# Kernel optimization log

Measured on AMD Instinct MI355X. Metric: run time of the kernel, lower is better.

Reference implementation:

```python
"""Hybrid bidirectional encoder layer (Hymba-style parallel head groups).

One combined input projection feeds two token-mixer head groups that read the
same residual-stream input:
  A) grouped-query attention (8 query heads / 2 kv heads, head_dim 64) with
     per-head RMS-normalised q/k and 2-D axial rotary positions over a
     (ROWS x GRID_W) token grid, bidirectional, swept in 128-query blocks;
  B) bidirectional HGRN2 gated linear recurrence with state expansion
     (4 heads, 128x128 state per head), forget gate with learned per-layer
     lower bound, chunkwise form, forward + backward scans summed.
Each branch carries its own SiLU gate path (Mamba-style widening) from the
combined projection. Branch outputs are concatenated over head groups and
passed through one output projection. DeepNorm post-norm residual:
  x <- LayerNorm(alpha * x + sublayer(x)).

Inputs:  x (BATCH, SEQ, D_MODEL) float32 plus stacked per-layer weights.
Output:  (BATCH, SEQ, D_MODEL).
"""
import jax, jax.numpy as jnp
from jax import lax
import numpy as np

D_MODEL = 1024
BATCH = 8
SEQ = 4096
DEPTH = 1

GRID_W = 64
MIX_WIDTH = 1024
ATTN_WIDTH = 512
HEAD_DIM = 64
N_Q_HEADS = ATTN_WIDTH // HEAD_DIM
N_KV_HEADS = 2
KV_WIDTH = N_KV_HEADS * HEAD_DIM
AXIS_DIM = HEAD_DIM // 2
ROPE_THETA = 10000.0
Q_BLOCK = 128
HG_WIDTH = 512
HG_EXPAND = 128
HG_HEADS = HG_WIDTH // HG_EXPAND
HG_CHUNK = 64
RMS_EPS = 1e-6
LN_EPS = 1e-5
DEEPNORM_ALPHA = (2 * DEPTH) ** 0.25
DEEPNORM_BETA = (8 * DEPTH) ** -0.25
IN_SIZES = (ATTN_WIDTH, KV_WIDTH, KV_WIDTH, ATTN_WIDTH,
            HG_WIDTH, HG_WIDTH, HG_WIDTH, HG_WIDTH, HG_WIDTH)
IN_WIDTH = sum(IN_SIZES)


def rms_norm(x, w):
    xf = x.astype(jnp.float32)
    y = xf * lax.rsqrt(jnp.mean(xf * xf, axis=-1, keepdims=True) + RMS_EPS)
    return y * w.astype(jnp.float32)


def layer_norm(x, w, b):
    xf = x.astype(jnp.float32)
    mu = jnp.mean(xf, axis=-1, keepdims=True)
    xc = xf - mu
    var = jnp.mean(xc * xc, axis=-1, keepdims=True)
    return xc * lax.rsqrt(var + LN_EPS) * w.astype(jnp.float32) + b.astype(jnp.float32)


def axial_rope_tables(seq_len):
    rows = seq_len // GRID_W
    row = jnp.repeat(jnp.arange(rows, dtype=jnp.int32), GRID_W).astype(jnp.float32)
    col = jnp.tile(jnp.arange(GRID_W, dtype=jnp.int32), rows).astype(jnp.float32)
    inv = ROPE_THETA ** (-jnp.arange(0, AXIS_DIM, 2, dtype=jnp.float32) / AXIS_DIM)
    ang_r = row[:, None] * inv[None, :]
    ang_c = col[:, None] * inv[None, :]
    return jnp.cos(ang_r), jnp.sin(ang_r), jnp.cos(ang_c), jnp.sin(ang_c)


def _rotate(x, cos, sin):
    x1, x2 = jnp.split(x, 2, axis=-1)
    c = cos[:, None, :]
    s = sin[:, None, :]
    return jnp.concatenate([x1 * c - x2 * s, x2 * c + x1 * s], axis=-1)


def axial_rope(x, tabs):
    cos_r, sin_r, cos_c, sin_c = tabs
    x_row, x_col = jnp.split(x, 2, axis=-1)
    return jnp.concatenate([_rotate(x_row, cos_r, sin_r), _rotate(x_col, cos_c, sin_c)], axis=-1)


def block_attention(q, k, v):
    B, S = q.shape[0], q.shape[1]
    nb = S // Q_BLOCK
    G = N_Q_HEADS // N_KV_HEADS
    qb = q.reshape(B, nb, Q_BLOCK, N_KV_HEADS, G, HEAD_DIM).transpose(1, 0, 2, 3, 4, 5)
    scale = HEAD_DIM ** -0.5

    def one_block(qblk):
        s = jnp.einsum('bqhgd,bkhd->bhgqk', qblk, k).astype(jnp.float32) * scale
        p = jax.nn.softmax(s, axis=-1).astype(v.dtype)
        return jnp.einsum('bhgqk,bkhd->bqhgd', p, v)

    o = lax.map(one_block, qb)
    return o.transpose(1, 0, 2, 3, 4, 5).reshape(B, S, N_Q_HEADS * HEAD_DIM)


def hgrn2_chunk_scan(q, logf, i):
    B, T, H, K = q.shape
    V = i.shape[-1]
    N = T // HG_CHUNK
    q = q.reshape(B, N, HG_CHUNK, H, K)
    logf = logf.reshape(B, N, HG_CHUNK, H, K)
    i = i.reshape(B, N, HG_CHUNK, H, V)
    k = -jnp.expm1(logf)
    b = jnp.cumsum(logf, axis=2)
    b_last = b[:, :, -1:]
    b_mid = b[:, :, HG_CHUNK // 2:HG_CHUNK // 2 + 1]
    qm = q * jnp.exp(b - b_mid)
    km = k * jnp.exp(b_mid - b)
    A = jnp.einsum('bnthk,bnshk->bnhts', qm, km)
    tril = jnp.tril(jnp.ones((HG_CHUNK, HG_CHUNK), dtype=bool))
    A = jnp.where(tril, A, 0.0)
    o_intra = jnp.einsum('bnhts,bnshv->bnthv', A, i)
    U = jnp.einsum('bnshk,bnshv->bnhkv', k * jnp.exp(b_last - b), i)
    decay = jnp.exp(b_last[:, :, 0])

    def step(S, inp):
        d, u = inp
        return d[..., None] * S + u, S

    S0 = jnp.zeros((B, H, K, V), jnp.float32)
    _, S_prev = lax.scan(step, S0, (decay.swapaxes(0, 1), U.swapaxes(0, 1)))
    o_inter = jnp.einsum('bnthk,nbhkv->bnthv', q * jnp.exp(b), S_prev)
    return (o_intra + o_inter).reshape(B, T, H, V)


def hgrn2_bidirectional(q, i, z_fwd, z_bwd, lb):
    B, S = q.shape[0], q.shape[1]
    heads = lambda a: a.astype(jnp.float32).reshape(B, S, HG_HEADS, HG_EXPAND)
    qh = heads(jax.nn.silu(q.astype(jnp.float32))) * (HG_EXPAND ** -0.5)
    ih = heads(i)
    lbh = lb.reshape(2, HG_HEADS, HG_EXPAND)
    logf_f = jnp.log(lbh[0] + (1.0 - lbh[0]) * jax.nn.sigmoid(heads(z_fwd)))
    logf_b = jnp.log(lbh[1] + (1.0 - lbh[1]) * jax.nn.sigmoid(heads(z_bwd)))
    o_f = hgrn2_chunk_scan(qh, logf_f, ih)
    o_b = hgrn2_chunk_scan(qh[:, ::-1], logf_b[:, ::-1], ih[:, ::-1])[:, ::-1]
    return o_f + o_b


def setup_inputs(seed: int = 0) -> dict:
    key = jax.random.key(seed)
    ks = jax.random.split(key, 12)
    f32 = jnp.float32
    x = jax.random.normal(ks[0], (BATCH, SEQ, D_MODEL), f32)
    col_scale = jnp.concatenate([
        jnp.full((s,), DEEPNORM_BETA if idx in (2, 5) else 1.0, f32)
        for idx, s in enumerate(IN_SIZES)])
    w_in = jax.random.normal(ks[1], (DEPTH, D_MODEL, IN_WIDTH), f32) * (D_MODEL ** -0.5) * col_scale
    q_norm_w = 1.0 + 0.02 * jax.random.normal(ks[2], (DEPTH, HEAD_DIM), f32)
    k_norm_w = 1.0 + 0.02 * jax.random.normal(ks[3], (DEPTH, HEAD_DIM), f32)
    attn_norm_w = 1.0 + 0.02 * jax.random.normal(ks[4], (DEPTH, ATTN_WIDTH), f32)
    hg_lb_logits = 0.1 * jax.random.normal(ks[5], (2, DEPTH + 1, HG_WIDTH), f32)
    hg_norm_w = 1.0 + 0.02 * jax.random.normal(ks[6], (DEPTH, HG_EXPAND), f32)
    w_out = jax.random.normal(ks[7], (DEPTH, MIX_WIDTH, D_MODEL), f32) * (MIX_WIDTH ** -0.5) * DEEPNORM_BETA
    ln_w = 1.0 + 0.02 * jax.random.normal(ks[8], (DEPTH, D_MODEL), f32)
    ln_b = 0.02 * jax.random.normal(ks[9], (DEPTH, D_MODEL), f32)
    return {"x": x, "w_in": w_in, "q_norm_w": q_norm_w, "k_norm_w": k_norm_w,
            "attn_norm_w": attn_norm_w, "hg_lb_logits": hg_lb_logits, "hg_norm_w": hg_norm_w,
            "w_out": w_out, "ln_w": ln_w, "ln_b": ln_b}


def reference(x, w_in, q_norm_w, k_norm_w, attn_norm_w, hg_lb_logits, hg_norm_w, w_out, ln_w, ln_b):
    B, S = x.shape[0], x.shape[1]
    dt = x.dtype
    tabs = axial_rope_tables(S)
    lb_all = jnp.cumsum(jax.nn.softmax(hg_lb_logits.astype(jnp.float32), axis=1), axis=1)
    splits = [int(v) for v in np.cumsum(IN_SIZES)[:-1]]
    for l in range(DEPTH):
        proj = jnp.einsum('bsd,de->bse', x, w_in[l])
        aq, ak, av, ag, hq, hi, hff, hfb, hg = jnp.split(proj, splits, axis=-1)
        q = rms_norm(aq.reshape(B, S, N_Q_HEADS, HEAD_DIM), q_norm_w[l])
        k = rms_norm(ak.reshape(B, S, N_KV_HEADS, HEAD_DIM), k_norm_w[l])
        q = axial_rope(q, tabs).astype(dt)
        k = axial_rope(k, tabs).astype(dt)
        v = av.reshape(B, S, N_KV_HEADS, HEAD_DIM)
        attn = block_attention(q, k, v)
        attn_branch = rms_norm(attn, attn_norm_w[l]) * jax.nn.silu(ag.astype(jnp.float32))
        o = hgrn2_bidirectional(hq, hi, hff, hfb, lb_all[:, l, :])
        o = rms_norm(o, hg_norm_w[l]).reshape(B, S, HG_WIDTH)
        hg_branch = o * jax.nn.silu(hg.astype(jnp.float32))
        mix = jnp.concatenate([attn_branch, hg_branch], axis=-1).astype(dt)
        y = jnp.einsum('bse,ed->bsd', mix, w_out[l])
        x = layer_norm(DEEPNORM_ALPHA * x + y, ln_w[l], ln_b[l]).astype(dt)
    return x
```

## Files before the change

### kernel.hip

```cpp
#include <hip/hip_runtime.h>
#include <hip/hip_cooperative_groups.h>
#include <stdint.h>
#include <stdio.h>

namespace cg = cooperative_groups;

#ifndef ONE_LAUNCH
#define ONE_LAUNCH 1
#endif
#ifndef PROBE_P1
#define PROBE_P1 0
#endif
#ifndef PROBE_HG
#define PROBE_HG 0
#endif
#ifndef PROBE_AT
#define PROBE_AT 0
#endif
#ifndef PROBE_P3
#define PROBE_P3 0
#endif

typedef __attribute__((ext_vector_type(8))) short bf16x8;
typedef __attribute__((ext_vector_type(4))) short s16x4;
// ... 104 lines not shown
      const int pos = i >> 4, j = i & 15;
      const float inv = powf(10000.f, -(float)(2 * j) / 32.f);
      const float ang = (float)pos * inv;
      p.rope[i] = make_float2(cosf(ang), sinf(ang));
    } else {
      const int ii = i - 1024, dir = ii >> 9, wcol = ii & 511;
      const float l0 = p.lb_logits[(dir * 2 + 0) * 512 + wcol], l1 = p.lb_logits[(dir * 2 + 1) * 512 + wcol];
      const float mx = fmaxf(l0, l1);
      const float e0 = expf(l0 - mx), e1 = expf(l1 - mx);
      p.lbv[ii] = e0 / (e0 + e1);
    }
  }
}

constexpr int GP = 72;
constexpr int GEMM_LDS = 2 * 2 * 128 * GP * 2;

DI void gemm_mainloop(const u16* __restrict__ A, const u16* __restrict__ B, int n0, int m0, char* smem, f32x16 (&acc)[2][2]) {
  const int tid = threadIdx.x, lane = tid & 63, w = __builtin_amdgcn_readfirstlane(tid >> 6);
  const int wn = w & 1, wm = w >> 1;
  const int lc = tid & 7, lr = tid >> 3;
  u16* sm = (u16*)smem;
  const u16* gA = A + (size_t)(n0 + lr) * 1024 + lc * 8;
  const u16* gB = B + (size_t)(m0 + lr) * 1024 + lc * 8;
#pragma unroll
  for (int a = 0; a < 2; ++a)
#pragma unroll
    for (int b = 0; b < 2; ++b)
#pragma unroll
      for (int i = 0; i < 16; ++i) acc[a][b][i] = 0.f;
// ... 51 lines not shown
        *(u32x4*)(sm + (0 * 128 + lr + 32 * j) * GP + lc * 8) = ra0[j];
        *(u32x4*)(sm + (1 * 128 + lr + 32 * j) * GP + lc * 8) = rb0[j];
      }
    }
    __syncthreads();
  }
#undef GEMM_COMPUTE
}

struct XMap { int xcc, rank, nloc; };
__device__ void phase1(const Params& p, char* smem, int bid, int nblk, const XMap xm) {
  const int lane = threadIdx.x & 63, w = threadIdx.x >> 6;
  const int wn = w & 1, wm = w >> 1;
  const int r0 = lane & 31, h0 = lane >> 5;
  const int ntiles = xm.xcc >= 0 ? 960 : (MTOK / 128) * 30;
  for (int tile = xm.xcc >= 0 ? xm.rank : bid; tile < ntiles; tile += xm.xcc >= 0 ? xm.nloc : nblk) {
    int mt, nt;
    if (xm.xcc >= 0) {
      int ml;
      if (tile < 768) { const int g = tile >> 8, rem = tile & 255, c = rem >> 6, q = rem & 63; ml = c * 8 + (q >> 3); nt = g * 8 + (q & 7); }
      else { const int t2 = tile - 768, c = t2 / 48, q = t2 % 48; ml = c * 8 + q / 6; nt = 24 + q % 6; }
      mt = xm.xcc * 32 + ml;
    } else { mt = tile / 30; nt = tile % 30; }
    f32x16 acc[2][2];
    gemm_mainloop(p.winT, p.xb, nt * 128, mt * 128, smem, acc);
    int r = r0, h = h0;
    asm volatile("" : "+v"(r), "+v"(h));
    const int mbase = mt * 128 + wm * 64;
    if (nt <= 4) {
      const bool isq = nt < 4;
      const int head = isq ? nt * 2 + wn : wn;
      const float* nw = isq ? p.q_norm_w : p.k_norm_w;
      const float sc = isq ? Q_PRESCALE : 1.0f;
#pragma unroll
      for (int b = 0; b < 2; ++b) {
        const int m = mbase + b * 32 + r;
        const int bi = m >> 12, s = m & 4095;
        const int rp = s >> 6, cp = s & 63;
        float ss = 0.f;
#pragma unroll
        for (int a = 0; a < 2; ++a)
#pragma unroll
          for (int i = 0; i < 16; ++i) ss += acc[a][b][i] * acc[a][b][i];
        ss += __shfl_xor(ss, 32);
        const float rstd = rsqrtf(ss * (1.f / 64.f) + 1e-6f);
        u16* dst0 = isq ? p.q + ((size_t)(bi * 8 + head) * SEQ + s) * 64 : p.k + ((size_t)(bi * 2 + head) * SEQ + s) * 64;
#pragma unroll
        for (int a = 0; a < 2; ++a) {
          const int pos = a == 0 ? rp : cp;
          float y[16], o[16];
#pragma unroll
          for (int i = 0; i < 16; ++i) y[i] = acc[a][b][i] * rstd * nw[a * 32 + crow(i, h)];
#pragma unroll
          for (int i = 0; i < 8; ++i) {
            const float2 cs = p.rope[pos * 16 + crow(i, h)];
            o[i] = (y[i] * cs.x - y[i + 8] * cs.y) * sc;
            o[i + 8] = (y[i + 8] * cs.x + y[i] * cs.y) * sc;
          }
#pragma unroll
          for (int g = 0; g < 4; ++g) {
            uint2 v; v.x = pack2(o[4 * g], o[4 * g + 1]); v.y = pack2(o[4 * g + 2], o[4 * g + 3]);
            *(uint2*)(dst0 + a * 32 + 8 * g + 4 * h) = v;
          }
        }
      }
    } else if (nt == 5) {
#pragma unroll
      for (int b = 0; b < 2; ++b) {
        const int m = mbase + b * 32 + r;
        const int bi = m >> 12, s = m & 4095;
        u16* dst0 = p.vT + ((size_t)(bi * 2 + wn) * 64) * SEQ + s;
#pragma unroll
        for (int a = 0; a < 2; ++a)
#pragma unroll
          for (int i = 0; i < 16; ++i) dst0[(size_t)(a * 32 + crow(i, h)) * SEQ] = f2bf(acc[a][b][i]);
      }
    } else {
      const int gi = (nt - 6) >> 2;
      const int cb = ((nt - 6) & 3) * 128 + wn * 64;
#pragma unroll
      for (int b = 0; b < 2; ++b) {
        const size_t m = mbase + b * 32 + r;
#pragma unroll
        for (int a = 0; a < 2; ++a)
#pragma unroll
          for (int g = 0; g < 4; ++g) {
            const int c = cb + a * 32 + 8 * g + 4 * h;
            float v[4];
#pragma unroll
            for (int e = 0; e < 4; ++e) v[e] = acc[a][b][4 * g + e];
            if (gi == 3 || gi == 4) {
              const float4 lb = *(const float4*)(p.lbv + (gi - 3) * 512 + c);
              float4 o;
              o.x = __logf(lb.x + (1.f - lb.x) * __builtin_amdgcn_rcpf(1.f + __expf(-v[0])));
              o.y = __logf(lb.y + (1.f - lb.y) * __builtin_amdgcn_rcpf(1.f + __expf(-v[1])));
              o.z = __logf(lb.z + (1.f - lb.z) * __builtin_amdgcn_rcpf(1.f + __expf(-v[2])));
              o.w = __logf(lb.w + (1.f - lb.w) * __builtin_amdgcn_rcpf(1.f + __expf(-v[3])));
              uint2 oh; oh.x = pack2h(o.x, o.y); oh.y = pack2h(o.z, o.w);
              *(uint2*)((gi == 3 ? p.lff : p.lfb) + m * 512 + c) = oh;
            } else {
              u16* dst = gi == 0 ? p.ga : gi == 1 ? p.hq : gi == 2 ? p.hi : p.gh;
              if (gi == 0 || gi == 5) {
#pragma unroll
                for (int e = 0; e < 4; ++e) v[e] = silu_f(v[e]);
              } else if (gi == 1) {
#pragma unroll
                for (int e = 0; e < 4; ++e) v[e] = silu_f(v[e]) * HQ_SCALE;
              }
              uint2 o; o.x = pack2(v[0], v[1]); o.y = pack2(v[2], v[3]);
              *(uint2*)(dst + m * 512 + c) = o;
            }
          }
      }
    }
  }
}


constexpr int AP = 72;
constexpr int ATT_LDS = 2 * 2 * 64 * AP * 2;
DI float fast_exp2(float x) { return __builtin_amdgcn_exp2f(x); }

__device__ void attn_item(const Params& p, char* smem, int item) {
  const int tid = threadIdx.x, lane = tid & 63, w = tid >> 6, r = lane & 31, h = lane >> 5;
  const int qb = item & 31, head = (item >> 5) & 7, bi = item >> 8;
  const int kvh = head >> 2;
  const int q0 = qb * 128 + w * 32;
  u16* sm = (u16*)smem;
  bf16x8 qf[4];
  {
    const u16* qp = p.q + ((size_t)(bi * 8 + head) * SEQ + q0 + r) * 64 + h * 8;
#pragma unroll
    for (int ks = 0; ks < 4; ++ks) qf[ks] = *(const bf16x8*)(qp + ks * 16);
  }
  const int lc = tid & 7, lr = tid >> 3;
  const u16* kg = p.k + (size_t)(bi * 2 + kvh) * SEQ * 64 + (size_t)lr * 64 + lc * 8;
  const u16* vg = p.vT + (size_t)(bi * 2 + kvh) * 64 * SEQ + (size_t)lr * SEQ + lc * 8;
  const int kw = lr * AP + lc * 8;
  const int vw = lr * AP + (lc >> 1) * 16 + (lc & 1) * 4;
  u32x4 rk[2], rv[2];
#pragma unroll
  for (int j = 0; j < 2; ++j) { rk[j] = *(const u32x4*)(kg + (size_t)j * 32 * 64); rv[j] = *(const u32x4*)(vg + (size_t)j * 32 * SEQ); }
  __syncthreads();
#pragma unroll
  for (int j = 0; j < 2; ++j) {
    *(u32x4*)(sm + kw + j * 32 * AP) = rk[j];
    u16* vd = sm + 64 * AP + vw + j * 32 * AP;
    *(u32x2*)(vd) = rv[j].xy; *(u32x2*)(vd + 8) = rv[j].zw;
  }
  __syncthreads();
  f32x16 o[2];
#pragma unroll
  for (int dt = 0; dt < 2; ++dt)
#pragma unroll
    for (int i = 0; i < 16; ++i) o[dt][i] = 0.f;
  float mrun = -INFINITY, lsum = 0.f;
  for (int t = 0; t < 64; ++t) {
    const int st = t & 1;
    if (t + 1 < 64) {
#pragma unroll
      for (int j = 0; j < 2; ++j) {
        rk[j] = *(const u32x4*)(kg + (size_t)((t + 1) * 64 + j * 32) * 64);
        rv[j] = *(const u32x4*)(vg + (size_t)j * 32 * SEQ + (t + 1) * 64);
      }
    }
    const u16* sK = sm + (st * 2 + 0) * 64 * AP;
    const u16* sV = sm + (st * 2 + 1) * 64 * AP;
    f32x16 sc[2];
#pragma unroll
    for (int kt2 = 0; kt2 < 2; ++kt2) {
#pragma unroll
      for (int i = 0; i < 16; ++i) sc[kt2][i] = 0.f;
#pragma unroll
      for (int ks = 0; ks < 4; ++ks) {
        const bf16x8 kf = *(const bf16x8*)(sK + (kt2 * 32 + r) * AP + ks * 16 + h * 8);
        sc[kt2] = MFMA32(kf, qf[ks], sc[kt2]);
      }
    }
    float mx = sc[0][0];
#pragma unroll
    for (int i = 1; i < 16; ++i) mx = fmaxf(mx, sc[0][i]);
#pragma unroll
    for (int i = 0; i < 16; ++i) mx = fmaxf(mx, sc[1][i]);
    mx = fmaxf(mx, __shfl_xor(mx, 32));
    if (__any(mx > mrun)) {
      const float mn = fmaxf(mrun, mx);
      const float al = fast_exp2(mrun - mn);
      lsum *= al;
#pragma unroll
      for (int dt = 0; dt < 2; ++dt)
#pragma unroll
        for (int i = 0; i < 16; ++i) o[dt][i] *= al;
      mrun = mn;
    }
#pragma unroll
    for (int kt2 = 0; kt2 < 2; ++kt2)
#pragma unroll
      for (int i = 0; i < 16; ++i) { const float e = fast_exp2(sc[kt2][i] - mrun); sc[kt2][i] = e; lsum += e; }
#pragma unroll
    for (int s2 = 0; s2 < 4; ++s2) {
      u32x4 pk;
      pk.x = pack2(sc[s2 >> 1][8 * (s2 & 1) + 0], sc[s2 >> 1][8 * (s2 & 1) + 1]);
      pk.y = pack2(sc[s2 >> 1][8 * (s2 & 1) + 2], sc[s2 >> 1][8 * (s2 & 1) + 3]);
      pk.z = pack2(sc[s2 >> 1][8 * (s2 & 1) + 4], sc[s2 >> 1][8 * (s2 & 1) + 5]);
      pk.w = pack2(sc[s2 >> 1][8 * (s2 & 1) + 6], sc[s2 >> 1][8 * (s2 & 1) + 7]);
      const bf16x8 pf = __builtin_bit_cast(bf16x8, pk);
#pragma unroll
      for (int dt = 0; dt < 2; ++dt) {
        const bf16x8 vf = *(const bf16x8*)(sV + (dt * 32 + r) * AP + s2 * 16 + h * 8);
        o[dt] = MFMA32(vf, pf, o[dt]);
      }
    }
    if (t + 1 < 64) {
      const int ns = st ^ 1;
#pragma unroll
      for (int j = 0; j < 2; ++j) {
        *(u32x4*)(sm + (ns * 2 + 0) * 64 * AP + kw + j * 32 * AP) = rk[j];
        u16* vd = sm + (ns * 2 + 1) * 64 * AP + vw + j * 32 * AP;
        *(u32x2*)(vd) = rv[j].xy; *(u32x2*)(vd + 8) = rv[j].zw;
      }
    }
    __syncthreads();
  }
  lsum += __shfl_xor(lsum, 32);
  const float il = 1.f / lsum;
  u16* op = p.attn + ((size_t)bi * SEQ + q0 + r) * 512 + head * 64 + 4 * h;
#pragma unroll
  for (int dt = 0; dt < 2; ++dt)
#pragma unroll
    for (int g = 0; g < 4; ++g) {
      u32x2 v; v.x = pack2(o[dt][4 * g] * il, o[dt][4 * g + 1] * il); v.y = pack2(o[dt][4 * g + 2] * il, o[dt][4 * g + 3] * il);
      *(u32x2*)(op + dt * 32 + 8 * g) = v;
    }
}


constexpr int HQP = 136;
constexpr int HSP = 72;
constexpr int H_QM = 0;
constexpr int H_KM = H_QM + 64 * HQP * 2;
constexpr int H_KUT = H_KM + 64 * HQP * 2;
constexpr int H_IT = H_KUT + 128 * HSP * 2;
constexpr int H_F32 = H_IT + 128 * HSP * 2;
constexpr int HG_LDS = H_F32 + 7 * 128 * 4;

__device__ void hgrn_item(const Params& p, char* smem, int item) {
  const int tid = threadIdx.x, lane = tid & 63, w = __builtin_amdgcn_readfirstlane(tid >> 6), r = lane & 31, h = lane >> 5;
  const int dir = item & 1, hh = (item >> 1) & 3, bi = item >> 3;
  u16* QM = (u16*)(smem + H_QM);
  u16* KM = (u16*)(smem + H_KM);
// ... 4 lines not shown
  float* first2 = tot + 512;
  float* emid = tot + 640;
  float* dec = tot + 768;
  const u16* lf = dir ? p.lfb : p.lff;
  u16* og = dir ? p.ob : p.of;
  const int kp = lane;
  const int k16 = (2 * kp) & 15, grp = k16 >> 2;
  const int pk0 = ((2 * kp) & ~15) | ((grp == 1 ? 2 : grp == 2 ? 1 : grp) << 2) | ((2 * kp) & 3);
  const int tp = tid & 31, vc = (tid >> 5) * 16;
  f32x16 S[4];
#pragma unroll
  for (int a = 0; a < 4; ++a)
#pragma unroll
    for (int i = 0; i < 16; ++i) S[a][i] = 0.f;
  const size_t colb = (size_t)hh * 128;
  uint32_t lgv[16], qv[16];
#define HG_LOAD(C)                                                                                   \
  {                                                                                                  \
    const int s0_ = dir ? SEQ - 64 * ((C) + 1) : 64 * (C);                                           \
    const size_t tb_ = (size_t)bi * SEQ + s0_;                                                       \
    _Pragma("unroll") for (int e = 0; e < 16; ++e) {                                                 \
      const int tau = 16 * w + e;                                                                    \
      const size_t tok = tb_ + (dir ? 63 - tau : tau);                                               \
      lgv[e] = *(const uint32_t*)((const char*)(lf + tok * 512 + colb) + (unsigned)(kp * 4));        \
      qv[e] = *(const uint32_t*)((const char*)(p.hq + tok * 512 + colb) + (unsigned)(kp * 4));       \
    }                                                                                                \
  }
  HG_LOAD(0)
  __syncthreads();
  for (int c = 0; c < 64; ++c) {
    const int s0 = dir ? SEQ - 64 * (c + 1) : 64 * c;
    const size_t tb = (size_t)bi * SEQ + s0;
    const size_t tok0 = tb + (dir ? 63 - 2 * tp : 2 * tp), tok1 = tb + (dir ? 62 - 2 * tp : 2 * tp + 1);
    const u32x4 ia0 = *(const u32x4*)(p.hi + tok0 * 512 + colb + vc), ia1 = *(const u32x4*)(p.hi + tok0 * 512 + colb + vc + 8);
    const u32x4 ib0 = *(const u32x4*)(p.hi + tok1 * 512 + colb + vc), ib1 = *(const u32x4*)(p.hi + tok1 * 512 + colb + vc + 8);
    {
      float2 run = make_float2(0.f, 0.f);
#pragma unroll
      for (int e = 0; e < 16; ++e) { run.x += h2f_lo(lgv[e]); run.y += h2f_hi(lgv[e]); }
      *(float2*)(tot + w * 128 + 2 * kp) = run;
      if (w == 2) *(float2*)(first2 + 2 * kp) = make_float2(h2f_lo(lgv[0]), h2f_hi(lgv[0]));
    }
    __syncthreads();
    {
      const float2 t0 = *(const float2*)(tot + 2 * kp), t1 = *(const float2*)(tot + 128 + 2 * kp);
// ... 35 lines not shown
        *(float2*)(emid + 2 * kp) = make_float2(__expf(bmid.x), __expf(bmid.y));
        *(float2*)(dec + 2 * kp) = make_float2(__expf(blast.x), __expf(blast.y));
      }
    }
    {
      uint32_t* d = (uint32_t*)(IT + vc * HSP + 2 * tp);
#pragma unroll
      for (int j = 0; j < 4; ++j) {
        d[(2 * j) * (HSP / 2)] = (ia0[j] & 0xffffu) | (ib0[j] << 16);
        d[(2 * j + 1) * (HSP / 2)] = (ia0[j] >> 16) | (ib0[j] & 0xffff0000u);
        d[(8 + 2 * j) * (HSP / 2)] = (ia1[j] & 0xffffu) | (ib1[j] << 16);
        d[(8 + 2 * j + 1) * (HSP / 2)] = (ia1[j] >> 16) | (ib1[j] & 0xffff0000u);
      }
    }
    __syncthreads();
    if (c + 1 < 64) HG_LOAD(c + 1)
    {
      const int ti = w >> 1, si = w & 1;
      f32x16 d;
#pragma unroll
      for (int i = 0; i < 16; ++i) d[i] = 0.f;
      if (w != 1) {
#pragma unroll
        for (int ks = 0; ks < 8; ++ks) {
          const bf16x8 af = *(const bf16x8*)(KM + (si * 32 + r) * HQP + ks * 16 + h * 8);
          const bf16x8 bf = *(const bf16x8*)(QM + (ti * 32 + r) * HQP + ks * 16 + h * 8);
          d = MFMA32(af, bf, d);
        }
      }
      __syncthreads();
      const int t = ti * 32 + r;
#pragma unroll
      for (int g = 0; g < 4; ++g) {
        const int sb = si * 32 + 8 * g + 4 * h;
        u32x2 v;
        v.x = pack2(sb + 0 <= t ? d[4 * g + 0] : 0.f, sb + 1 <= t ? d[4 * g + 1] : 0.f);
        v.y = pack2(sb + 2 <= t ? d[4 * g + 2] : 0.f, sb + 3 <= t ? d[4 * g + 3] : 0.f);
        *(u32x2*)(AM + t * HSP + sb) = v;
      }
    }
    __syncthreads();
    bf16x8 ifr[4];
#pragma unroll
    for (int s4 = 0; s4 < 4; ++s4) ifr[s4] = *(const bf16x8*)(IT + (w * 32 + r) * HSP + 16 * s4 + 8 * h);
    {
      bf16x8 sp[8];
#pragma unroll
      for (int ks = 0; ks < 8; ++ks) {
        const int kt4 = ks >> 1, hf = ks & 1;
        const float4 ea = *(const float4*)(emid + kt4 * 32 + 16 * hf + 4 * h);
        const float4 eb = *(const float4*)(emid + kt4 * 32 + 16 * hf + 8 + 4 * h);
        u32x4 pk;
        pk.x = pack2(S[kt4][8 * hf + 0] * ea.x, S[kt4][8 * hf + 1] * ea.y);
        pk.y = pack2(S[kt4][8 * hf + 2] * ea.z, S[kt4][8 * hf + 3] * ea.w);
        pk.z = pack2(S[kt4][8 * hf + 4] * eb.x, S[kt4][8 * hf + 5] * eb.y);
        pk.w = pack2(S[kt4][8 * hf + 6] * eb.z, S[kt4][8 * hf + 7] * eb.w);
        sp[ks] = __builtin_bit_cast(bf16x8, pk);
      }
#pragma unroll
      for (int ti = 0; ti < 2; ++ti) {
        f32x16 oa;
#pragma unroll
        for (int i = 0; i < 16; ++i) oa[i] = 0.f;
#pragma unroll
        for (int s4 = 0; s4 < (ti == 0 ? 2 : 4); ++s4) {
          const bf16x8 am = *(const bf16x8*)(AM + (ti * 32 + r) * HSP + 16 * s4 + 8 * h);
          oa = MFMA32(am, ifr[s4], oa);
        }
#pragma unroll
        for (int ks = 0; ks < 8; ++ks) {
          const bf16x8 qf = *(const bf16x8*)(QM + (ti * 32 + r) * HQP + ks * 16 + 8 * h);
          oa = MFMA32(qf, sp[ks], oa);
        }
#pragma unroll
        for (int i = 0; i < 16; ++i) {
          const int tau = ti * 32 + crow(i, h);
          const size_t tok = tb + (dir ? 63 - tau : tau);
          og[tok * 512 + colb + w * 32 + r] = f2bf(oa[i]);
        }
      }
    }
#pragma unroll
    for (int kt4 = 0; kt4 < 4; ++kt4) {
#pragma unroll
      for (int g = 0; g < 4; ++g) {
        const float4 dd = *(const float4*)(dec + kt4 * 32 + 8 * g + 4 * h);
        S[kt4][4 * g + 0] *= dd.x; S[kt4][4 * g + 1] *= dd.y; S[kt4][4 * g + 2] *= dd.z; S[kt4][4 * g + 3] *= dd.w;
      }
#pragma unroll
      for (int s4 = 0; s4 < 4; ++s4) {
        const bf16x8 kf = *(const bf16x8*)(KUT + (kt4 * 32 + r) * HSP + 16 * s4 + 8 * h);
        S[kt4] = MFMA32(kf, ifr[s4], S[kt4]);
      }
    }
    __syncthreads();
  }
#undef HG_LOAD
}

__global__ __launch_bounds__(256) void naive_attn(Params p) {
  const int gid = blockIdx.x * 256 + threadIdx.x;
  const int s = gid & 4095, bh = gid >> 12, head = bh & 7, bi = bh >> 3, kvh = head >> 2;
  float qv[64], acc[64];
  const u16* qp = p.q + ((size_t)(bi * 8 + head) * SEQ + s) * 64;
#pragma unroll
  for (int d = 0; d < 64; ++d) { qv[d] = bf2f(qp[d]); acc[d] = 0.f; }
  float mx = -INFINITY, l = 0.f;
// ... 101 lines not shown
        rstd = rsqrtf(ss * (1.f / 128.f) + 1e-6f);
#pragma unroll
        for (int e = 0; e < 8; ++e) r[e] = a[e] * rstd * wh[e] * g[e];
        o1.x = pack2(r[0], r[1]); o1.y = pack2(r[2], r[3]); o1.z = pack2(r[4], r[5]); o1.w = pack2(r[6], r[7]);
        *(uint4*)(mix + (size_t)m * 1024 + 512 + lane * 8) = o1;
      }
    }
  }
}

__device__ void phase3(const Params& p, char* smem, int bid, int nblk, const XMap xm) {
  const int lane = threadIdx.x & 63, w = threadIdx.x >> 6;
  const int wn = w & 1, wm = w >> 1;
  const int r0 = lane & 31, h0 = lane >> 5;
  const int ntiles = xm.xcc >= 0 ? 256 : (MTOK / 128) * 8;
  for (int tile = xm.xcc >= 0 ? xm.rank : bid; tile < ntiles; tile += xm.xcc >= 0 ? xm.nloc : nblk) {
    int mt, nt;
    if (xm.xcc >= 0) { const int c = tile >> 6, q = tile & 63; mt = xm.xcc * 32 + c * 8 + (q >> 3); nt = q & 7; }
    else { mt = tile >> 3; nt = tile & 7; }
    f32x16 acc[2][2];
    gemm_mainloop(p.woutT, p.mix, nt * 128, mt * 128, smem, acc);
    int r = r0, h = h0;
    asm volatile("" : "+v"(r), "+v"(h));
#pragma unroll
    for (int b = 0; b < 2; ++b) {
      const size_t m = mt * 128 + wm * 64 + b * 32 + r;
#pragma unroll
      for (int a = 0; a < 2; ++a)
#pragma unroll
        for (int g = 0; g < 4; ++g) {
          const int n = nt * 128 + wn * 64 + a * 32 + 8 * g + 4 * h;
          const float4 xv = *(const float4*)(p.x + m * 1024 + n);
          float4 o;
          o.x = DN_ALPHA * xv.x + acc[a][b][4 * g + 0];
          o.y = DN_ALPHA * xv.y + acc[a][b][4 * g + 1];
          o.z = DN_ALPHA * xv.z + acc[a][b][4 * g + 2];
          o.w = DN_ALPHA * xv.w + acc[a][b][4 * g + 3];
          *(float4*)(p.z + m * 1024 + n) = o;
        }
    }
  }
}

__device__ void phase4(const Params& p, int bid, int nblk) {
  const int lane = threadIdx.x & 63, w = threadIdx.x >> 6;
  const int stride = nblk * 4;
  for (int m0 = bid * 4 + w; m0 < MTOK; m0 += 4 * stride) {
    float4 v[4][4];
#pragma unroll
    for (int u = 0; u < 4; ++u) {
      const int m = m0 + u * stride;
      if (m < MTOK) {
        const float4* row = (const float4*)(p.z + (size_t)m * 1024);
#pragma unroll
// ... 99 lines not shown

constexpr int MEGA_LDS = HG_LDS > GEMM_LDS ? HG_LDS : GEMM_LDS;
__global__ void __launch_bounds__(256, 2) mega_kernel(Params p) {
  __shared__ __attribute__((aligned(16))) char smem[MEGA_LDS];
  __shared__ uint4 xb_words;
  __shared__ int s_item;
  __shared__ int s_xm[4];
  cg::grid_group grid = cg::this_grid();
  const int bid = blockIdx.x, nblk = gridDim.x;
  if (threadIdx.x == 0) xb_words = make_uint4(0u, 0u, 0u, 0u);
  __syncthreads();
  unsigned my_rank;
  XcdBarrier xb = xcd_barrier_post(p.bar, (volatile LAS unsigned*)&xb_words, my_rank);
  if (p.out == nullptr) grid.sync();
  phase0(p, smem, bid, nblk);
  xcd_barrier(xb);
  if (threadIdx.x == 0) {
    unsigned sum = 0;
#pragma unroll
    for (int j = 0; j < 8; ++j) sum += xb_ld(&p.bar[XB_XCNT(j)]);
    const bool ok = sum == (unsigned)nblk && xb.x < 8u && xb_words.y == 8u;
    s_xm[0] = ok ? (int)xb.x : -1; s_xm[1] = (int)my_rank; s_xm[2] = (int)xb_words.x;
  }
  __syncthreads();
  XMap xm; xm.xcc = s_xm[0]; xm.rank = s_xm[1]; xm.nloc = s_xm[2];
  phase1(p, smem, bid, nblk, xm);
  xcd_barrier(xb);
  if (bid < 64) hgrn_item(p, smem, bid);
  for (;;) {
    __syncthreads();
    if (threadIdx.x == 0) s_item = atomicAdd(p.ctr, 1);
    __syncthreads();
    const int it = s_item;
    if (it >= 2048) break;
    attn_item(p, smem, it);
  }
  xcd_barrier(xb);
  phase_mix(p, bid, nblk);
  xcd_barrier(xb);
  phase3(p, smem, bid, nblk, xm);
  xcd_barrier(xb);
  phase4(p, bid, nblk);
}

__global__ __launch_bounds__(256) void k_phase0(Params p) { __shared__ __attribute__((aligned(16))) char smem[64 * 65 * 4]; phase0(p, smem, blockIdx.x, gridDim.x); }
__global__ __launch_bounds__(256) void k_phase1(Params p) { __shared__ __attribute__((aligned(16))) char smem[GEMM_LDS]; XMap xm; xm.xcc = -1; xm.rank = 0; xm.nloc = 1; phase1(p, smem, blockIdx.x, gridDim.x, xm); }
__global__ __launch_bounds__(256) void k_attn(Params p) { __shared__ __attribute__((aligned(16))) char smem[ATT_LDS]; for (int it = blockIdx.x; it < 2048; it += gridDim.x) attn_item(p, smem, it); }
__global__ __launch_bounds__(256) void k_hgrn(Params p) { __shared__ __attribute__((aligned(16))) char smem[HG_LDS]; for (int it = blockIdx.x; it < 64; it += gridDim.x) hgrn_item(p, smem, it); }
__global__ __launch_bounds__(256) void k_mix(Params p) { phase_mix(p, blockIdx.x, gridDim.x); }
__global__ __launch_bounds__(256) void k_phase3(Params p) { __shared__ __attribute__((aligned(16))) char smem[GEMM_LDS]; XMap xm; xm.xcc = -1; xm.rank = 0; xm.nloc = 1; phase3(p, smem, blockIdx.x, gridDim.x, xm); }
__global__ __launch_bounds__(256) void k_phase4(Params p) { phase4(p, blockIdx.x, gridDim.x); }

extern "C" void kernel_launch(void* const* d_in, const int* in_sizes, int n_in, void* d_out, int out_size, void* d_ws, size_t ws_size,
// ... 57 lines not shown
```

Before: 1.169 ms.

## Stage GEMM epilogues through LDS, pipeline attention QK, restructure HGRN output MFMAs

The phase1 and phase3 GEMM epilogues now write accumulator tiles into shared memory and then emit coalesced 16-byte row stores (and coalesced residual reads of x), replacing the scattered per-lane global stores. The attention loop is software-pipelined: QK^T for the next key tile is computed before the softmax/PV of the current one, with K prefetched two tiles ahead. The HGRN intra-chunk output computes both 32-row halves together with precomputed byte offsets, and the state update reloads fragments from shared memory instead of keeping them in registers. Probe macros (off by default) are added to repeat phases for timing. The extra LDS round trips and syncs add latency, and the attention pipelining raises register pressure.

```diff
diff --git a/kernel.hip b/kernel.hip
--- a/kernel.hip
+++ b/kernel.hip
@@ -7,6 +7,12 @@
 
 #ifndef ONE_LAUNCH
 #define ONE_LAUNCH 1
+#endif
+#ifndef PROBE_P0
+#define PROBE_P0 0
+#endif
+#ifndef PROBE_MIX
+#define PROBE_MIX 0
 #endif
 #ifndef PROBE_P1
 #define PROBE_P1 0
@@ -142,6 +148,8 @@
 }
 
 constexpr int GP = 72;
+constexpr int EP = 136;
+constexpr int EPF = 132;
 constexpr int GEMM_LDS = 2 * 2 * 128 * GP * 2;
 
 DI void gemm_mainloop(const u16* __restrict__ A, const u16* __restrict__ B, int n0, int m0, char* smem, f32x16 (&acc)[2][2]) {
@@ -223,7 +231,8 @@
   const int wn = w & 1, wm = w >> 1;
   const int r0 = lane & 31, h0 = lane >> 5;
   const int ntiles = xm.xcc >= 0 ? 960 : (MTOK / 128) * 30;
-  for (int tile = xm.xcc >= 0 ? xm.rank : bid; tile < ntiles; tile += xm.xcc >= 0 ? xm.nloc : nblk) {
+  for (int tile0 = xm.xcc >= 0 ? xm.rank : bid; tile0 < ntiles * (1 + PROBE_P1); tile0 += xm.xcc >= 0 ? xm.nloc : nblk) {
+    const int tile = tile0 >= ntiles ? tile0 - ntiles : tile0;
     int mt, nt;
     if (xm.xcc >= 0) {
       int ml;
@@ -235,16 +244,16 @@
     gemm_mainloop(p.winT, p.xb, nt * 128, mt * 128, smem, acc);
     int r = r0, h = h0;
     asm volatile("" : "+v"(r), "+v"(h));
+    u16* T = (u16*)smem;
     const int mbase = mt * 128 + wm * 64;
     if (nt <= 4) {
       const bool isq = nt < 4;
-      const int head = isq ? nt * 2 + wn : wn;
       const float* nw = isq ? p.q_norm_w : p.k_norm_w;
       const float sc = isq ? Q_PRESCALE : 1.0f;
 #pragma unroll
       for (int b = 0; b < 2; ++b) {
         const int m = mbase + b * 32 + r;
-        const int bi = m >> 12, s = m & 4095;
+        const int s = m & 4095;
         const int rp = s >> 6, cp = s & 63;
         float ss = 0.f;
 #pragma unroll
@@ -253,7 +262,7 @@
           for (int i = 0; i < 16; ++i) ss += acc[a][b][i] * acc[a][b][i];
         ss += __shfl_xor(ss, 32);
         const float rstd = rsqrtf(ss * (1.f / 64.f) + 1e-6f);
-        u16* dst0 = isq ? p.q + ((size_t)(bi * 8 + head) * SEQ + s) * 64 : p.k + ((size_t)(bi * 2 + head) * SEQ + s) * 64;
+        u16* trow = T + (wm * 64 + b * 32 + r) * EP + wn * 64 + 4 * h;
 #pragma unroll
         for (int a = 0; a < 2; ++a) {
           const int pos = a == 0 ? rp : cp;
@@ -268,47 +277,40 @@
           }
 #pragma unroll
           for (int g = 0; g < 4; ++g) {
-            uint2 v; v.x = pack2(o[4 * g], o[4 * g + 1]); v.y = pack2(o[4 * g + 2], o[4 * g + 3]);
-            *(uint2*)(dst0 + a * 32 + 8 * g + 4 * h) = v;
+            u32x2 v; v.x = pack2(o[4 * g], o[4 * g + 1]); v.y = pack2(o[4 * g + 2], o[4 * g + 3]);
+            *(u32x2*)(trow + a * 32 + 8 * g) = v;
           }
         }
       }
     } else if (nt == 5) {
 #pragma unroll
-      for (int b = 0; b < 2; ++b) {
-        const int m = mbase + b * 32 + r;
-        const int bi = m >> 12, s = m & 4095;
-        u16* dst0 = p.vT + ((size_t)(bi * 2 + wn) * 64) * SEQ + s;
+      for (int b = 0; b < 2; ++b)
 #pragma unroll
         for (int a = 0; a < 2; ++a)
 #pragma unroll
-          for (int i = 0; i < 16; ++i) dst0[(size_t)(a * 32 + crow(i, h)) * SEQ] = f2bf(acc[a][b][i]);
-      }
+          for (int i = 0; i < 16; ++i) T[(wn * 64 + a * 32 + crow(i, h)) * EP + wm * 64 + b * 32 + r] = f2bf(acc[a][b][i]);
     } else {
       const int gi = (nt - 6) >> 2;
       const int cb = ((nt - 6) & 3) * 128 + wn * 64;
 #pragma unroll
       for (int b = 0; b < 2; ++b) {
-        const size_t m = mbase + b * 32 + r;
+        u16* trow = T + (wm * 64 + b * 32 + r) * EP + wn * 64 + 4 * h;
 #pragma unroll
         for (int a = 0; a < 2; ++a)
 #pragma unroll
           for (int g = 0; g < 4; ++g) {
-            const int c = cb + a * 32 + 8 * g + 4 * h;
             float v[4];
 #pragma unroll
             for (int e = 0; e < 4; ++e) v[e] = acc[a][b][4 * g + e];
+            u32x2 o;
             if (gi == 3 || gi == 4) {
-              const float4 lb = *(const float4*)(p.lbv + (gi - 3) * 512 + c);
-              float4 o;
-              o.x = __logf(lb.x + (1.f - lb.x) * __builtin_amdgcn_rcpf(1.f + __expf(-v[0])));
-              o.y = __logf(lb.y + (1.f - lb.y) * __builtin_amdgcn_rcpf(1.f + __expf(-v[1])));
-              o.z = __logf(lb.z + (1.f - lb.z) * __builtin_amdgcn_rcpf(1.f + __expf(-v[2])));
-              o.w = __logf(lb.w + (1.f - lb.w) * __builtin_amdgcn_rcpf(1.f + __expf(-v[3])));
-              uint2 oh; oh.x = pack2h(o.x, o.y); oh.y = pack2h(o.z, o.w);
-              *(uint2*)((gi == 3 ? p.lff : p.lfb) + m * 512 + c) = oh;
+              const float4 lb = *(const float4*)(p.lbv + (gi - 3) * 512 + cb + a * 32 + 8 * g + 4 * h);
+              const float ox = __logf(lb.x + (1.f - lb.x) * __builtin_amdgcn_rcpf(1.f + __expf(-v[0])));
+              const float oy = __logf(lb.y + (1.f - lb.y) * __builtin_amdgcn_rcpf(1.f + __expf(-v[1])));
+              const float oz = __logf(lb.z + (1.f - lb.z) * __builtin_amdgcn_rcpf(1.f + __expf(-v[2])));
+              const float ow = __logf(lb.w + (1.f - lb.w) * __builtin_amdgcn_rcpf(1.f + __expf(-v[3])));
+              o.x = pack2h(ox, oy); o.y = pack2h(oz, ow);
             } else {
-              u16* dst = gi == 0 ? p.ga : gi == 1 ? p.hq : gi == 2 ? p.hi : p.gh;
               if (gi == 0 || gi == 5) {
 #pragma unroll
                 for (int e = 0; e < 4; ++e) v[e] = silu_f(v[e]);
@@ -316,22 +318,42 @@
 #pragma unroll
                 for (int e = 0; e < 4; ++e) v[e] = silu_f(v[e]) * HQ_SCALE;
               }
-              uint2 o; o.x = pack2(v[0], v[1]); o.y = pack2(v[2], v[3]);
-              *(uint2*)(dst + m * 512 + c) = o;
+              o.x = pack2(v[0], v[1]); o.y = pack2(v[2], v[3]);
             }
+            *(u32x2*)(trow + a * 32 + 8 * g) = o;
           }
       }
     }
-  }
-}
-
+    __syncthreads();
+    {
+      const int tid = threadIdx.x;
+      const int ch = tid & 15, rw = tid >> 4;
+      const int bi = (mt * 128) >> 12, s0 = (mt * 128) & 4095;
+      u16* dbase; size_t rstride;
+      if (nt < 4)       { dbase = p.q + ((size_t)(bi * 8 + nt * 2 + (ch >> 3)) * SEQ + s0) * 64 + (ch & 7) * 8; rstride = 64; }
+      else if (nt == 4) { dbase = p.k + ((size_t)(bi * 2 + (ch >> 3)) * SEQ + s0) * 64 + (ch & 7) * 8; rstride = 64; }
+      else if (nt == 5) { dbase = p.vT + (size_t)(bi * 2) * 64 * SEQ + s0 + ch * 8; rstride = SEQ; }
+      else {
+        const int gi = (nt - 6) >> 2;
+        u16* gb = gi == 0 ? p.ga : gi == 1 ? p.hq : gi == 2 ? p.hi : gi == 3 ? p.lff : gi == 4 ? p.lfb : p.gh;
+        dbase = gb + (size_t)(mt * 128) * 512 + ((nt - 6) & 3) * 128 + ch * 8; rstride = 512;
+      }
+#pragma unroll
+      for (int j = 0; j < 8; ++j) {
+        const int row = j * 16 + rw;
+        const u32x4 v = *(const u32x4*)(T + row * EP + ch * 8);
+        *(u32x4*)(dbase + (size_t)row * rstride) = v;
+      }
+    }
+  }
+}
 
 constexpr int AP = 72;
 constexpr int ATT_LDS = 2 * 2 * 64 * AP * 2;
 DI float fast_exp2(float x) { return __builtin_amdgcn_exp2f(x); }
 
 __device__ void attn_item(const Params& p, char* smem, int item) {
-  const int tid = threadIdx.x, lane = tid & 63, w = tid >> 6, r = lane & 31, h = lane >> 5;
+  const int tid = threadIdx.x, lane = tid & 63, w = __builtin_amdgcn_readfirstlane(tid >> 6), r = lane & 31, h = lane >> 5;
   const int qb = item & 31, head = (item >> 5) & 7, bi = item >> 8;
   const int kvh = head >> 2;
   const int q0 = qb * 128 + w * 32;
@@ -348,15 +370,23 @@
   const int kw = lr * AP + lc * 8;
   const int vw = lr * AP + (lc >> 1) * 16 + (lc & 1) * 4;
   u32x4 rk[2], rv[2];
-#pragma unroll
-  for (int j = 0; j < 2; ++j) { rk[j] = *(const u32x4*)(kg + (size_t)j * 32 * 64); rv[j] = *(const u32x4*)(vg + (size_t)j * 32 * SEQ); }
+#define ATT_LOADK(T) _Pragma("unroll") for (int j = 0; j < 2; ++j) rk[j] = *(const u32x4*)(kg + (size_t)((T) * 64 + j * 32) * 64);
+#define ATT_LOADV(T) _Pragma("unroll") for (int j = 0; j < 2; ++j) rv[j] = *(const u32x4*)(vg + (size_t)j * 32 * SEQ + (T) * 64);
+#define ATT_STOREK(S) _Pragma("unroll") for (int j = 0; j < 2; ++j) *(u32x4*)(sm + (S) * 64 * AP + kw + j * 32 * AP) = rk[j];
+#define ATT_STOREV(S) _Pragma("unroll") for (int j = 0; j < 2; ++j) { u16* vd = sm + (2 + (S)) * 64 * AP + vw + j * 32 * AP; *(u32x2*)(vd) = rv[j].xy; *(u32x2*)(vd + 8) = rv[j].zw; }
+#define ATT_QK(DST, S)                                                                      \
+  _Pragma("unroll") for (int kt2 = 0; kt2 < 2; ++kt2) {                                     \
+    _Pragma("unroll") for (int i = 0; i < 16; ++i) DST[kt2][i] = 0.f;                       \
+    _Pragma("unroll") for (int ks = 0; ks < 4; ++ks) {                                      \
+      const bf16x8 kf = *(const bf16x8*)(sm + (S) * 64 * AP + (kt2 * 32 + r) * AP + ks * 16 + h * 8); \
+      DST[kt2] = MFMA32(kf, qf[ks], DST[kt2]);                                              \
+    }                                                                                       \
+  }
+  ATT_LOADK(0) ATT_LOADV(0)
   __syncthreads();
-#pragma unroll
-  for (int j = 0; j < 2; ++j) {
-    *(u32x4*)(sm + kw + j * 32 * AP) = rk[j];
-    u16* vd = sm + 64 * AP + vw + j * 32 * AP;
-    *(u32x2*)(vd) = rv[j].xy; *(u32x2*)(vd + 8) = rv[j].zw;
-  }
+  ATT_STOREK(0) ATT_STOREV(0)
+  ATT_LOADK(1)
+  ATT_STOREK(1)
   __syncthreads();
   f32x16 o[2];
 #pragma unroll
@@ -364,73 +394,55 @@
 #pragma unroll
     for (int i = 0; i < 16; ++i) o[dt][i] = 0.f;
   float mrun = -INFINITY, lsum = 0.f;
-  for (int t = 0; t < 64; ++t) {
-    const int st = t & 1;
-    if (t + 1 < 64) {
-#pragma unroll
-      for (int j = 0; j < 2; ++j) {
-        rk[j] = *(const u32x4*)(kg + (size_t)((t + 1) * 64 + j * 32) * 64);
-        rv[j] = *(const u32x4*)(vg + (size_t)j * 32 * SEQ + (t + 1) * 64);
-      }
-    }
-    const u16* sK = sm + (st * 2 + 0) * 64 * AP;
-    const u16* sV = sm + (st * 2 + 1) * 64 * AP;
-    f32x16 sc[2];
-#pragma unroll
-    for (int kt2 = 0; kt2 < 2; ++kt2) {
-#pragma unroll
-      for (int i = 0; i < 16; ++i) sc[kt2][i] = 0.f;
-#pragma unroll
-      for (int ks = 0; ks < 4; ++ks) {
-        const bf16x8 kf = *(const bf16x8*)(sK + (kt2 * 32 + r) * AP + ks * 16 + h * 8);
-        sc[kt2] = MFMA32(kf, qf[ks], sc[kt2]);
-      }
-    }
-    float mx = sc[0][0];
-#pragma unroll
-    for (int i = 1; i < 16; ++i) mx = fmaxf(mx, sc[0][i]);
-#pragma unroll
-    for (int i = 0; i < 16; ++i) mx = fmaxf(mx, sc[1][i]);
-    mx = fmaxf(mx, __shfl_xor(mx, 32));
-    if (__any(mx > mrun)) {
-      const float mn = fmaxf(mrun, mx);
-      const float al = fast_exp2(mrun - mn);
-      lsum *= al;
-#pragma unroll
-      for (int dt = 0; dt < 2; ++dt)
-#pragma unroll
-        for (int i = 0; i < 16; ++i) o[dt][i] *= al;
-      mrun = mn;
-    }
-#pragma unroll
-    for (int kt2 = 0; kt2 < 2; ++kt2)
-#pragma unroll
-      for (int i = 0; i < 16; ++i) { const float e = fast_exp2(sc[kt2][i] - mrun); sc[kt2][i] = e; lsum += e; }
-#pragma unroll
-    for (int s2 = 0; s2 < 4; ++s2) {
-      u32x4 pk;
-      pk.x = pack2(sc[s2 >> 1][8 * (s2 & 1) + 0], sc[s2 >> 1][8 * (s2 & 1) + 1]);
-      pk.y = pack2(sc[s2 >> 1][8 * (s2 & 1) + 2], sc[s2 >> 1][8 * (s2 & 1) + 3]);
-      pk.z = pack2(sc[s2 >> 1][8 * (s2 & 1) + 4], sc[s2 >> 1][8 * (s2 & 1) + 5]);
-      pk.w = pack2(sc[s2 >> 1][8 * (s2 & 1) + 6], sc[s2 >> 1][8 * (s2 & 1) + 7]);
-      const bf16x8 pf = __builtin_bit_cast(bf16x8, pk);
-#pragma unroll
-      for (int dt = 0; dt < 2; ++dt) {
-        const bf16x8 vf = *(const bf16x8*)(sV + (dt * 32 + r) * AP + s2 * 16 + h * 8);
-        o[dt] = MFMA32(vf, pf, o[dt]);
-      }
-    }
-    if (t + 1 < 64) {
-      const int ns = st ^ 1;
-#pragma unroll
-      for (int j = 0; j < 2; ++j) {
-        *(u32x4*)(sm + (ns * 2 + 0) * 64 * AP + kw + j * 32 * AP) = rk[j];
-        u16* vd = sm + (ns * 2 + 1) * 64 * AP + vw + j * 32 * AP;
-        *(u32x2*)(vd) = rv[j].xy; *(u32x2*)(vd + 8) = rv[j].zw;
-      }
-    }
-    __syncthreads();
-  }
+  f32x16 sa[2], sb[2];
+  ATT_QK(sa, 0)
+  __syncthreads();
+#define ATT_STEP(CUR, NXT, T)                                                               \
+  {                                                                                         \
+    const int t_ = (T);                                                                     \
+    if (t_ + 2 < 64) { ATT_LOADK(t_ + 2) }                                                  \
+    if (t_ + 1 < 64) { ATT_LOADV(t_ + 1) }                                                  \
+    if (t_ + 1 < 64) { ATT_QK(NXT, (t_ + 1) & 1) }                                          \
+    float mx = CUR[0][0];                                                                   \
+    _Pragma("unroll") for (int i = 1; i < 16; ++i) mx = fmaxf(mx, CUR[0][i]);               \
+    _Pragma("unroll") for (int i = 0; i < 16; ++i) mx = fmaxf(mx, CUR[1][i]);               \
+    mx = fmaxf(mx, __shfl_xor(mx, 32));                                                     \
+    if (__any(mx > mrun)) {                                                                 \
+      const float mn = fmaxf(mrun, mx);                                                     \
+      const float al = fast_exp2(mrun - mn);                                                \
+      lsum *= al;                                                                           \
+      _Pragma("unroll") for (int dt = 0; dt < 2; ++dt)                                      \
+        _Pragma("unroll") for (int i = 0; i < 16; ++i) o[dt][i] *= al;                      \
+      mrun = mn;                                                                            \
+    }                                                                                       \
+    _Pragma("unroll") for (int kt2 = 0; kt2 < 2; ++kt2)                                     \
+      _Pragma("unroll") for (int i = 0; i < 16; ++i) { const float e = fast_exp2(CUR[kt2][i] - mrun); CUR[kt2][i] = e; lsum += e; } \
+    _Pragma("unroll") for (int s2 = 0; s2 < 4; ++s2) {                                      \
+      u32x4 pk;                                                                             \
+      pk.x = pack2(CUR[s2 >> 1][8 * (s2 & 1) + 0], CUR[s2 >> 1][8 * (s2 & 1) + 1]);         \
+      pk.y = pack2(CUR[s2 >> 1][8 * (s2 & 1) + 2], CUR[s2 >> 1][8 * (s2 & 1) + 3]);         \
+      pk.z = pack2(CUR[s2 >> 1][8 * (s2 & 1) + 4], CUR[s2 >> 1][8 * (s2 & 1) + 5]);         \
+      pk.w = pack2(CUR[s2 >> 1][8 * (s2 & 1) + 6], CUR[s2 >> 1][8 * (s2 & 1) + 7]);         \
+      const bf16x8 pf = __builtin_bit_cast(bf16x8, pk);                                     \
+      _Pragma("unroll") for (int dt = 0; dt < 2; ++dt) {                                    \
+        const bf16x8 vf = *(const bf16x8*)(sm + (2 + (t_ & 1)) * 64 * AP + (dt * 32 + r) * AP + s2 * 16 + h * 8); \
+        o[dt] = MFMA32(vf, pf, o[dt]);                                                      \
+      }                                                                                     \
+    }                                                                                       \
+    if (t_ + 2 < 64) { ATT_STOREK(t_ & 1) }                                                 \
+    if (t_ + 1 < 64) { ATT_STOREV((t_ + 1) & 1) }                                           \
+    __syncthreads();                                                                        \
+  }
+  for (int t = 0; t < 64; t += 2) {
+    ATT_STEP(sa, sb, t)
+    ATT_STEP(sb, sa, t + 1)
+  }
+#undef ATT_STEP
+#undef ATT_QK
+#undef ATT_LOADK
+#undef ATT_LOADV
+#undef ATT_STOREK
+#undef ATT_STOREV
   lsum += __shfl_xor(lsum, 32);
   const float il = 1.f / lsum;
   u16* op = p.attn + ((size_t)bi * SEQ + q0 + r) * 512 + head * 64 + 4 * h;
@@ -442,7 +454,6 @@
       *(u32x2*)(op + dt * 32 + 8 * g) = v;
     }
 }
-
 
 constexpr int HQP = 136;
 constexpr int HSP = 72;
@@ -477,6 +488,7 @@
 #pragma unroll
     for (int i = 0; i < 16; ++i) S[a][i] = 0.f;
   const size_t colb = (size_t)hh * 128;
+  const unsigned olane = (unsigned)((dir ? 4 - 4 * h : 4 * h) * 1024 + (hh * 128 + w * 32 + r) * 2);
   uint32_t lgv[16], qv[16];
 #define HG_LOAD(C)                                                                                   \
   {                                                                                                  \
@@ -491,7 +503,16 @@
   }
   HG_LOAD(0)
   __syncthreads();
-  for (int c = 0; c < 64; ++c) {
+  for (int c0 = 0; c0 < 64 * (1 + PROBE_HG); ++c0) {
+    const int c = c0 & 63;
+#if PROBE_HG
+    if (c0 == 64) {
+#pragma unroll
+      for (int a = 0; a < 4; ++a)
+#pragma unroll
+        for (int i = 0; i < 16; ++i) S[a][i] = 0.f;
+    }
+#endif
     const int s0 = dir ? SEQ - 64 * (c + 1) : 64 * c;
     const size_t tb = (size_t)bi * SEQ + s0;
     const size_t tok0 = tb + (dir ? 63 - 2 * tp : 2 * tp), tok1 = tb + (dir ? 62 - 2 * tp : 2 * tp + 1);
@@ -557,7 +578,7 @@
       }
     }
     __syncthreads();
-    if (c + 1 < 64) HG_LOAD(c + 1)
+    if (c0 + 1 < 64 * (1 + PROBE_HG)) HG_LOAD((c + 1) & 63)
     {
       const int ti = w >> 1, si = w & 1;
       f32x16 d;
@@ -583,11 +604,20 @@
       }
     }
     __syncthreads();
-    bf16x8 ifr[4];
-#pragma unroll
-    for (int s4 = 0; s4 < 4; ++s4) ifr[s4] = *(const bf16x8*)(IT + (w * 32 + r) * HSP + 16 * s4 + 8 * h);
     {
-      bf16x8 sp[8];
+      f32x16 oa0, oa1;
+#pragma unroll
+      for (int i = 0; i < 16; ++i) { oa0[i] = 0.f; oa1[i] = 0.f; }
+#pragma unroll
+      for (int s4 = 0; s4 < 4; ++s4) {
+        const bf16x8 ifr = *(const bf16x8*)(IT + (w * 32 + r) * HSP + 16 * s4 + 8 * h);
+        const bf16x8 am1 = *(const bf16x8*)(AM + (32 + r) * HSP + 16 * s4 + 8 * h);
+        oa1 = MFMA32(am1, ifr, oa1);
+        if (s4 < 2) {
+          const bf16x8 am0 = *(const bf16x8*)(AM + r * HSP + 16 * s4 + 8 * h);
+          oa0 = MFMA32(am0, ifr, oa0);
+        }
+      }
 #pragma unroll
       for (int ks = 0; ks < 8; ++ks) {
         const int kt4 = ks >> 1, hf = ks & 1;
@@ -598,29 +628,20 @@
         pk.y = pack2(S[kt4][8 * hf + 2] * ea.z, S[kt4][8 * hf + 3] * ea.w);
         pk.z = pack2(S[kt4][8 * hf + 4] * eb.x, S[kt4][8 * hf + 5] * eb.y);
         pk.w = pack2(S[kt4][8 * hf + 6] * eb.z, S[kt4][8 * hf + 7] * eb.w);
-        sp[ks] = __builtin_bit_cast(bf16x8, pk);
-      }
-#pragma unroll
-      for (int ti = 0; ti < 2; ++ti) {
-        f32x16 oa;
-#pragma unroll
-        for (int i = 0; i < 16; ++i) oa[i] = 0.f;
-#pragma unroll
-        for (int s4 = 0; s4 < (ti == 0 ? 2 : 4); ++s4) {
-          const bf16x8 am = *(const bf16x8*)(AM + (ti * 32 + r) * HSP + 16 * s4 + 8 * h);
-          oa = MFMA32(am, ifr[s4], oa);
-        }
-#pragma unroll
-        for (int ks = 0; ks < 8; ++ks) {
-          const bf16x8 qf = *(const bf16x8*)(QM + (ti * 32 + r) * HQP + ks * 16 + 8 * h);
-          oa = MFMA32(qf, sp[ks], oa);
-        }
-#pragma unroll
-        for (int i = 0; i < 16; ++i) {
-          const int tau = ti * 32 + crow(i, h);
-          const size_t tok = tb + (dir ? 63 - tau : tau);
-          og[tok * 512 + colb + w * 32 + r] = f2bf(oa[i]);
-        }
+        const bf16x8 sp = __builtin_bit_cast(bf16x8, pk);
+        const bf16x8 qf0 = *(const bf16x8*)(QM + r * HQP + ks * 16 + 8 * h);
+        const bf16x8 qf1 = *(const bf16x8*)(QM + (32 + r) * HQP + ks * 16 + 8 * h);
+        oa0 = MFMA32(qf0, sp, oa0);
+        oa1 = MFMA32(qf1, sp, oa1);
+      }
+      char* ogb = (char*)og + olane;
+#pragma unroll
+      for (int i = 0; i < 16; ++i) {
+        const int ci = (i & 3) + 8 * (i >> 2);
+        const size_t r0 = dir ? tb + 59 - ci : tb + ci;
+        const size_t r1 = dir ? tb + 27 - ci : tb + 32 + ci;
+        *(u16*)(ogb + r0 * 1024) = f2bf(oa0[i]);
+        *(u16*)(ogb + r1 * 1024) = f2bf(oa1[i]);
       }
     }
 #pragma unroll
@@ -630,10 +651,14 @@
         const float4 dd = *(const float4*)(dec + kt4 * 32 + 8 * g + 4 * h);
         S[kt4][4 * g + 0] *= dd.x; S[kt4][4 * g + 1] *= dd.y; S[kt4][4 * g + 2] *= dd.z; S[kt4][4 * g + 3] *= dd.w;
       }
-#pragma unroll
-      for (int s4 = 0; s4 < 4; ++s4) {
+    }
+#pragma unroll
+    for (int s4 = 0; s4 < 4; ++s4) {
+      const bf16x8 ifr = *(const bf16x8*)(IT + (w * 32 + r) * HSP + 16 * s4 + 8 * h);
+#pragma unroll
+      for (int kt4 = 0; kt4 < 4; ++kt4) {
         const bf16x8 kf = *(const bf16x8*)(KUT + (kt4 * 32 + r) * HSP + 16 * s4 + 8 * h);
-        S[kt4] = MFMA32(kf, ifr[s4], S[kt4]);
+        S[kt4] = MFMA32(kf, ifr, S[kt4]);
       }
     }
     __syncthreads();
@@ -765,7 +790,8 @@
   const int wn = w & 1, wm = w >> 1;
   const int r0 = lane & 31, h0 = lane >> 5;
   const int ntiles = xm.xcc >= 0 ? 256 : (MTOK / 128) * 8;
-  for (int tile = xm.xcc >= 0 ? xm.rank : bid; tile < ntiles; tile += xm.xcc >= 0 ? xm.nloc : nblk) {
+  for (int tile0 = xm.xcc >= 0 ? xm.rank : bid; tile0 < ntiles * (1 + PROBE_P3); tile0 += xm.xcc >= 0 ? xm.nloc : nblk) {
+    const int tile = tile0 >= ntiles ? tile0 - ntiles : tile0;
     int mt, nt;
     if (xm.xcc >= 0) { const int c = tile >> 6, q = tile & 63; mt = xm.xcc * 32 + c * 8 + (q >> 3); nt = q & 7; }
     else { mt = tile >> 3; nt = tile & 7; }
@@ -773,22 +799,38 @@
     gemm_mainloop(p.woutT, p.mix, nt * 128, mt * 128, smem, acc);
     int r = r0, h = h0;
     asm volatile("" : "+v"(r), "+v"(h));
+    float* T = (float*)smem;
 #pragma unroll
     for (int b = 0; b < 2; ++b) {
-      const size_t m = mt * 128 + wm * 64 + b * 32 + r;
+      float* trow = T + (wm * 64 + b * 32 + r) * EPF + wn * 64 + 4 * h;
 #pragma unroll
       for (int a = 0; a < 2; ++a)
 #pragma unroll
         for (int g = 0; g < 4; ++g) {
-          const int n = nt * 128 + wn * 64 + a * 32 + 8 * g + 4 * h;
-          const float4 xv = *(const float4*)(p.x + m * 1024 + n);
           float4 o;
-          o.x = DN_ALPHA * xv.x + acc[a][b][4 * g + 0];
-          o.y = DN_ALPHA * xv.y + acc[a][b][4 * g + 1];
-          o.z = DN_ALPHA * xv.z + acc[a][b][4 * g + 2];
-          o.w = DN_ALPHA * xv.w + acc[a][b][4 * g + 3];
-          *(float4*)(p.z + m * 1024 + n) = o;
+          o.x = acc[a][b][4 * g + 0]; o.y = acc[a][b][4 * g + 1]; o.z = acc[a][b][4 * g + 2]; o.w = acc[a][b][4 * g + 3];
+          *(float4*)(trow + a * 32 + 8 * g) = o;
         }
+    }
+    __syncthreads();
+    {
+      const int tid = threadIdx.x;
+      const int ch = tid & 31, rw = tid >> 5;
+      const size_t gofs = (size_t)(mt * 128) * 1024 + nt * 128 + ch * 4;
+#pragma unroll
+      for (int j0 = 0; j0 < 16; j0 += 4) {
+        float4 xv[4];
+#pragma unroll
+        for (int u = 0; u < 4; ++u) xv[u] = *(const float4*)(p.x + gofs + (size_t)((j0 + u) * 8 + rw) * 1024);
+#pragma unroll
+        for (int u = 0; u < 4; ++u) {
+          const int row = (j0 + u) * 8 + rw;
+          const float4 y = *(const float4*)(T + row * EPF + ch * 4);
+          float4 o;
+          o.x = DN_ALPHA * xv[u].x + y.x; o.y = DN_ALPHA * xv[u].y + y.y; o.z = DN_ALPHA * xv[u].z + y.z; o.w = DN_ALPHA * xv[u].w + y.w;
+          *(float4*)(p.z + gofs + (size_t)row * 1024) = o;
+        }
+      }
     }
   }
 }
@@ -918,6 +960,9 @@
   XcdBarrier xb = xcd_barrier_post(p.bar, (volatile LAS unsigned*)&xb_words, my_rank);
   if (p.out == nullptr) grid.sync();
   phase0(p, smem, bid, nblk);
+#if PROBE_P0
+  phase0(p, smem, bid, nblk);
+#endif
   xcd_barrier(xb);
   if (threadIdx.x == 0) {
     unsigned sum = 0;
@@ -935,12 +980,15 @@
     __syncthreads();
     if (threadIdx.x == 0) s_item = atomicAdd(p.ctr, 1);
     __syncthreads();
-    const int it = s_item;
-    if (it >= 2048) break;
-    attn_item(p, smem, it);
+    const int it = __builtin_amdgcn_readfirstlane(s_item);
+    if (it >= 2048 * (1 + PROBE_AT)) break;
+    attn_item(p, smem, it & 2047);
   }
   xcd_barrier(xb);
   phase_mix(p, bid, nblk);
+#if PROBE_MIX
+  phase_mix(p, bid, nblk);
+#endif
   xcd_barrier(xb);
   phase3(p, smem, bid, nblk, xm);
   xcd_barrier(xb);
```

New measurement: 1.126 ms. -3.7%, faster.
